# Kernel tuning notes

Hardware: AMD Instinct MI355X
Metric: run time of the kernel (lower is better)

## Reference

```python
import jax, jax.numpy as jnp
from jax import lax
import numpy as np

D_MODEL = 1024
BATCH = 8
SEQ = 2048
DEPTH = 1
DEC_BATCH = 128
DEC_SEQ = 1
PAST_LEN = 8192
PAGE_SIZE = 128

MLA_HEADS = 8
MLA_NOPE = 64
MLA_ROPE = 32
MLA_VDIM = 64
MLA_Q_RANK = 256
MLA_KV_RANK = 128
MLA_SCALE = (MLA_NOPE + MLA_ROPE) ** -0.5
ROPE_THETA = 10000.0
Q_BLOCK = 128
GLA_HEADS = 4
GLA_DK = 64
GLA_DV = 128
GLA_GATE_RANK = 16
GLA_TAU = 16.0
GLA_CHUNK = 64

MLA_WIDTH = MLA_HEADS * MLA_VDIM
GLA_WIDTH = GLA_HEADS * GLA_DV
MIX_WIDTH = MLA_WIDTH + GLA_WIDTH
IN_SPLITS = (MLA_Q_RANK, MLA_KV_RANK, MLA_ROPE, MLA_WIDTH, GLA_HEADS * GLA_DK, GLA_HEADS * GLA_DK, GLA_WIDTH, GLA_GATE_RANK, GLA_WIDTH)
IN_WIDTH = MLA_Q_RANK + MLA_KV_RANK + MLA_ROPE + MLA_WIDTH + 2 * GLA_HEADS * GLA_DK + GLA_WIDTH + GLA_GATE_RANK + GLA_WIDTH
DEEPNORM_ALPHA = (2 * DEPTH) ** 0.25
DEEPNORM_BETA = (8 * DEPTH) ** -0.25
NORM_EPS = 1e-6


F32 = jnp.float32


def rms_norm(x, g):
    xf = x.astype(F32)
    y = xf * lax.rsqrt(jnp.mean(xf * xf, axis=-1, keepdims=True) + NORM_EPS)
    return (y * g.astype(F32)).astype(x.dtype)


def layer_norm(x, g, b):
    xf = x.astype(F32)
    mu = jnp.mean(xf, axis=-1, keepdims=True)
    var = jnp.mean(jnp.square(xf - mu), axis=-1, keepdims=True)
    y = (xf - mu) * lax.rsqrt(var + NORM_EPS)
    return (y * g.astype(F32) + b.astype(F32)).astype(x.dtype)


def rope_cos_sin(pos):
    inv = ROPE_THETA ** (-jnp.arange(0, MLA_ROPE, 2, dtype=F32) / MLA_ROPE)
    ang = pos.astype(F32)[:, None] * inv[None, :]
    return jnp.cos(ang), jnp.sin(ang)


def apply_rope(x, cos, sin):
    half = MLA_ROPE // 2
    xf = x.astype(F32)
    x1, x2 = xf[..., :half], xf[..., half:]
    return jnp.concatenate([x1 * cos - x2 * sin, x2 * cos + x1 * sin], axis=-1).astype(x.dtype)


def ada_modulation(c, w_ada, b_ada):
    mod = jax.nn.silu(c) @ w_ada + b_ada
    shift, scale, gate = jnp.split(mod, 3, axis=-1)
    return shift, scale, gate


def project(h, cos, sin, w_in, q_norm_g, w_uq, kv_norm_g, w_gate_up, b_gate):
    B, S = h.shape[0], h.shape[1]
    z = h @ w_in
    offs = [int(o) for o in np.cumsum(IN_SPLITS)[:-1]]
    cq, ckv, kr, g_mla, gq, gk, gv, glr, g_gla = jnp.split(z, offs, axis=-1)
    q = (rms_norm(cq, q_norm_g) @ w_uq).reshape(B, S, MLA_HEADS, MLA_NOPE + MLA_ROPE)
    q_nope = q[..., :MLA_NOPE]
    q_rope = apply_rope(q[..., MLA_NOPE:], cos[:, None, :], sin[:, None, :])
    ckv = rms_norm(ckv, kv_norm_g)
    kr = apply_rope(kr, cos, sin)
    gla_q = gq.reshape(B, S, GLA_HEADS, GLA_DK) * (GLA_DK ** -0.5)
    gla_k = gk.reshape(B, S, GLA_HEADS, GLA_DK)
    gla_v = gv.reshape(B, S, GLA_HEADS, GLA_DV)
    log_a = jax.nn.log_sigmoid((glr @ w_gate_up + b_gate).astype(F32)) / GLA_TAU
    log_a = log_a.reshape(B, S, GLA_HEADS, GLA_DK)
    return q_nope, q_rope, ckv, kr, g_mla, gla_q, gla_k, gla_v, log_a, g_gla


def mla_prompt(q_nope, q_rope, ckv, kr, w_uk, w_uv):
    B, S = q_nope.shape[0], q_nope.shape[1]
    k_nope = jnp.einsum('bsr,rhn->bshn', ckv, w_uk)
    v = jnp.einsum('bsr,rhv->bshv', ckv, w_uv)
    nb = S // Q_BLOCK
    qn_b = q_nope.reshape(B, nb, Q_BLOCK, MLA_HEADS, MLA_NOPE).transpose(1, 0, 2, 3, 4)
    qr_b = q_rope.reshape(B, nb, Q_BLOCK, MLA_HEADS, MLA_ROPE).transpose(1, 0, 2, 3, 4)
    key_pos = jnp.arange(S)

    def block(args):
        i, qn, qr = args
        s = jnp.einsum('bqhn,bkhn->bhqk', qn, k_nope) + jnp.einsum('bqhp,bkp->bhqk', qr, kr)
        s = s.astype(F32) * MLA_SCALE
        q_pos = i * Q_BLOCK + jnp.arange(Q_BLOCK)
        s = jnp.where(key_pos[None, :] <= q_pos[:, None], s, -jnp.inf)
        p = jax.nn.softmax(s, axis=-1).astype(v.dtype)
        return jnp.einsum('bhqk,bkhv->bqhv', p, v)

    o = lax.map(block, (jnp.arange(nb), qn_b, qr_b))
    return o.transpose(1, 0, 2, 3, 4).reshape(B, S, MLA_HEADS, MLA_VDIM)


def mla_sample(q_nope, q_rope, ckv_new, kr_new, cache_lat, cache_kr, page_table, w_uk, w_uv):
    Bd, Sd = q_nope.shape[0], q_nope.shape[1]
    lat_past = cache_lat[page_table].reshape(Bd, -1, MLA_KV_RANK)
    kr_past = cache_kr[page_table].reshape(Bd, -1, MLA_ROPE)
    q_lat = jnp.einsum('bshn,rhn->bshr', q_nope, w_uk)
    s_past = jnp.einsum('bshr,btr->bhst', q_lat, lat_past) + jnp.einsum('bshp,btp->bhst', q_rope, kr_past)
    s_new = jnp.einsum('bshr,btr->bhst', q_lat, ckv_new) + jnp.einsum('bshp,btp->bhst', q_rope, kr_new)
    causal = jnp.tril(jnp.ones((Sd, Sd), dtype=bool))
    s_new = jnp.where(causal, s_new.astype(F32), -jnp.inf)
    s = jnp.concatenate([s_past.astype(F32), s_new], axis=-1) * MLA_SCALE
    lat_all = jnp.concatenate([lat_past, ckv_new], axis=1)
    p = jax.nn.softmax(s, axis=-1).astype(lat_all.dtype)
    o_lat = jnp.einsum('bhst,btr->bshr', p, lat_all)
    return jnp.einsum('bshr,rhv->bshv', o_lat, w_uv)


def gla_chunked(q, k, v, log_a):
    B, S = q.shape[0], q.shape[1]
    nc = S // GLA_CHUNK

    def to_chunks(t):
        d = t.shape[-1]
        return t.astype(F32).reshape(B, nc, GLA_CHUNK, GLA_HEADS, d).transpose(1, 0, 3, 2, 4)

    xs = (to_chunks(q), to_chunks(k), to_chunks(v), to_chunks(log_a))
    causal = jnp.tril(jnp.ones((GLA_CHUNK, GLA_CHUNK), dtype=bool))

    def step(state, inp):
        qc, kc, vc, gc = inp
        b = jnp.cumsum(gc, axis=2)
        o_inter = jnp.einsum('bhcd,bhde->bhce', qc * jnp.exp(b), state)
        diff = b[:, :, :, None, :] - b[:, :, None, :, :]
        dec = jnp.exp(jnp.where(causal[None, None, :, :, None], diff, -jnp.inf))
        att = jnp.einsum('bhid,bhjd,bhijd->bhij', qc, kc, dec)
        o_intra = jnp.einsum('bhij,bhje->bhie', att, vc)
        b_last = b[:, :, -1:, :]
        new_state = jnp.exp(b_last[:, :, 0, :])[..., None] * state + jnp.einsum('bhcd,bhce->bhde', kc * jnp.exp(b_last - b), vc)
        return new_state, o_inter + o_intra

    s0 = jnp.zeros((B, GLA_HEADS, GLA_DK, GLA_DV), F32)
    s_fin, o = lax.scan(step, s0, xs)
    o = o.transpose(1, 0, 3, 2, 4).reshape(B, S, GLA_HEADS, GLA_DV)
    return o.astype(v.dtype), s_fin.astype(v.dtype)


def gla_recurrent(q, k, v, log_a, state0):
    xs = tuple(t.astype(F32).transpose(1, 0, 2, 3) for t in (q, k, v, log_a))

    def step(state, inp):
        qt, kt, vt, gt = inp
        state = jnp.exp(gt)[..., None] * state + kt[..., None] * vt[..., None, :]
        return state, jnp.einsum('bhd,bhde->bhe', qt, state)

    s_fin, o = lax.scan(step, state0.astype(F32), xs)
    return o.transpose(1, 0, 2, 3).astype(v.dtype), s_fin.astype(state0.dtype)


def finish(x, mla_o, gla_o, g_mla, g_gla, gla_norm_g, w_out, gate_c, ln_g, ln_b):
    B, S = x.shape[0], x.shape[1]
    mla = mla_o.reshape(B, S, MLA_WIDTH) * jax.nn.silu(g_mla)
    gla = rms_norm(gla_o, gla_norm_g).reshape(B, S, GLA_WIDTH) * jax.nn.silu(g_gla)
    sub = jnp.concatenate([mla, gla], axis=-1) @ w_out
    return layer_norm(DEEPNORM_ALPHA * x + gate_c[:, None, :] * sub, ln_g, ln_b)


def setup_inputs(seed: int = 0) -> dict:
    key = jax.random.key(seed)
    ks = jax.random.split(key, 24)
    n_pages = PAST_LEN // PAGE_SIZE
    n_used = DEC_BATCH * n_pages
    n_phys = n_used + max(1, n_used // 4)
    nrm = jax.random.normal
    page_table = jax.random.permutation(ks[0], n_phys)[:n_used].reshape(DEC_BATCH, n_pages).astype(jnp.int32)
    return {
        "x_prompt": nrm(ks[1], (BATCH, SEQ, D_MODEL), F32),
        "x_sample": nrm(ks[2], (DEC_BATCH, DEC_SEQ, D_MODEL), F32),
        "cache_kv_latent": nrm(ks[3], (DEPTH, n_phys, PAGE_SIZE, MLA_KV_RANK), F32),
        "cache_k_rope": nrm(ks[4], (DEPTH, n_phys, PAGE_SIZE, MLA_ROPE), F32),
        "state_gla": nrm(ks[5], (DEPTH, DEC_BATCH, GLA_HEADS, GLA_DK, GLA_DV), F32),
        "page_table": page_table,
        "c_prompt": nrm(ks[6], (BATCH, D_MODEL), F32),
        "c_sample": nrm(ks[7], (DEC_BATCH, D_MODEL), F32),
        "w_ada": nrm(ks[8], (DEPTH, D_MODEL, 3 * D_MODEL), F32) * (0.5 * D_MODEL ** -0.5),
        "b_ada": nrm(ks[9], (DEPTH, 3 * D_MODEL), F32) * 0.02,
        "w_in": nrm(ks[10], (DEPTH, D_MODEL, IN_WIDTH), F32) * D_MODEL ** -0.5,
        "q_norm_g": 1.0 + 0.01 * nrm(ks[11], (DEPTH, MLA_Q_RANK), F32),
        "w_uq": nrm(ks[12], (DEPTH, MLA_Q_RANK, MLA_HEADS * (MLA_NOPE + MLA_ROPE)), F32) * MLA_Q_RANK ** -0.5,
        "kv_norm_g": 1.0 + 0.01 * nrm(ks[13], (DEPTH, MLA_KV_RANK), F32),
        "w_uk": nrm(ks[14], (DEPTH, MLA_KV_RANK, MLA_HEADS, MLA_NOPE), F32) * MLA_KV_RANK ** -0.5,
        "w_uv": nrm(ks[15], (DEPTH, MLA_KV_RANK, MLA_HEADS, MLA_VDIM), F32) * MLA_KV_RANK ** -0.5,
        "w_gate_up": nrm(ks[16], (DEPTH, GLA_GATE_RANK, GLA_HEADS * GLA_DK), F32) * GLA_GATE_RANK ** -0.5,
        "b_gate": nrm(ks[17], (DEPTH, GLA_HEADS * GLA_DK), F32) * 0.02,
        "gla_norm_g": 1.0 + 0.01 * nrm(ks[18], (DEPTH, GLA_HEADS, GLA_DV), F32),
        "w_out": nrm(ks[19], (DEPTH, MIX_WIDTH, D_MODEL), F32) * (MIX_WIDTH ** -0.5 * DEEPNORM_BETA),
        "ln_g": 1.0 + 0.01 * nrm(ks[20], (DEPTH, D_MODEL), F32),
        "ln_b": 0.01 * nrm(ks[21], (DEPTH, D_MODEL), F32),
    }


def reference(x_prompt, x_sample, cache_kv_latent, cache_k_rope, state_gla, page_table, c_prompt, c_sample,
              w_ada, b_ada, w_in, q_norm_g, w_uq, kv_norm_g, w_uk, w_uv, w_gate_up, b_gate, gla_norm_g,
              w_out, ln_g, ln_b):
    cos_p, sin_p = rope_cos_sin(jnp.arange(x_prompt.shape[1], dtype=jnp.int32))
    past_len = page_table.shape[1] * PAGE_SIZE
    cos_s, sin_s = rope_cos_sin(past_len + jnp.arange(x_sample.shape[1], dtype=jnp.int32))
    xp, xs = x_prompt, x_sample
    lat_p, kr_p, st_p, lat_s, kr_s, st_s = [], [], [], [], [], []
    for l in range(DEPTH):
        shift, scale, gate = ada_modulation(c_prompt, w_ada[l], b_ada[l])
        h = xp * (1.0 + scale[:, None, :]) + shift[:, None, :]
        qn, qr, ckv, kr, g_mla, gq, gk, gv, la, g_gla = project(h, cos_p, sin_p, w_in[l], q_norm_g[l], w_uq[l], kv_norm_g[l], w_gate_up[l], b_gate[l])
        mla_o = mla_prompt(qn, qr, ckv, kr, w_uk[l], w_uv[l])
        gla_o, s_fin = gla_chunked(gq, gk, gv, la)
        xp = finish(xp, mla_o, gla_o, g_mla, g_gla, gla_norm_g[l], w_out[l], gate, ln_g[l], ln_b[l])
# ... rest of the reference not shown
```

## Files before the change

### kernel.hip

```cpp
#include <hip/hip_runtime.h>
#include <cstdint>
#include <cstdio>

typedef __bf16 bf16x8 __attribute__((ext_vector_type(8)));
typedef __bf16 bf16x4 __attribute__((ext_vector_type(4)));
typedef __bf16 bf16x2 __attribute__((ext_vector_type(2)));
typedef float f32x16 __attribute__((ext_vector_type(16)));
typedef float f32x4 __attribute__((ext_vector_type(4)));
typedef float f32x2 __attribute__((ext_vector_type(2)));
typedef unsigned u32x4 __attribute__((ext_vector_type(4)));
typedef unsigned u32x2 __attribute__((ext_vector_type(2)));

#define NTHR 512
#define N_LAUNCHES 1
#define REP_PH (-1)
#define LDS_BYTES 143360
#define LDS_BASE 256

constexpr int DM = 1024, SEQ = 2048, NB = 8, NTOK = 16384, NDEC = 128, RT = NTOK + NDEC;
constexpr int NPAGES = 64;
constexpr float NORM_EPS = 1e-6f;
constexpr float LOG2E = 1.4426950408889634f;
constexpr float QSCALE = 0.10206207261596577f * 1.4426950408889634f;
constexpr float DN_ALPHA = 1.189207115002721f;
// ... 639 lines not shown
#pragma unroll
            for (int m = 0; m < 2; ++m)
#pragma unroll
                for (int g = 0; g < 4; ++g) {
                    const int tok = 32 * m + l31;
                    if (!is_s) {
                        *(u32x2*)(Q + (size_t)tok * 96 + 32 * j + 8 * g + 4 * hh) = pk4(q[m][4 * g] * QSCALE, q[m][4 * g + 1] * QSCALE, q[m][4 * g + 2] * QSCALE, q[m][4 * g + 3] * QSCALE);
                    } else if (j == 2) {
                        *(u32x2*)(QLR + ((size_t)(srow0 + tok) * 8 + h) * 160 + 128 + 8 * g + 4 * hh) = pk4(q[m][4 * g] * QSCALE, q[m][4 * g + 1] * QSCALE, q[m][4 * g + 2] * QSCALE, q[m][4 * g + 3] * QSCALE);
                    } else {
                        *(u32x2*)(Z + tok * ZS + qoff + (32 * j + 8 * g + 4 * hh) * 2) = pk4(q[m][4 * g], q[m][4 * g + 1], q[m][4 * g + 2], q[m][4 * g + 3]);
                    }
                }
        }
        if (is_s) {
            asm volatile("s_waitcnt lgkmcnt(0)" ::: "memory");
            const __bf16* wukb = (const __bf16*)(p.ws + WS_WUKB);
#pragma unroll 1
            for (int rt = 0; rt < 4; ++rt) {
                f32x16 ql[2];
#pragma unroll
                for (int m = 0; m < 2; ++m)
#pragma unroll
                    for (int r = 0; r < 16; ++r) ql[m][r] = 0.f;
#pragma unroll
                for (int ks = 0; ks < 4; ++ks) {
                    const bf16x8 b0 = *(const bf16x8*)(Z + l31 * ZS + qoff + (16 * ks + 8 * hh) * 2);
                    const bf16x8 b1 = *(const bf16x8*)(Z + (32 + l31) * ZS + qoff + (16 * ks + 8 * hh) * 2);
                    const bf16x8 a = *(const bf16x8*)(wukb + ((size_t)(32 * rt + l31) * 8 + h) * 64 + 16 * ks + 8 * hh);
                    ql[0] = mfma32(a, b0, ql[0]); ql[1] = mfma32(a, b1, ql[1]);
                }
#pragma unroll
                for (int m = 0; m < 2; ++m)
#pragma unroll
                    for (int g = 0; g < 4; ++g)
                        *(u32x2*)(QLR + ((size_t)(srow0 + 32 * m + l31) * 8 + h) * 160 + 32 * rt + 8 * g + 4 * hh) =
                            pk4(ql[m][4 * g] * QSCALE, ql[m][4 * g + 1] * QSCALE, ql[m][4 * g + 2] * QSCALE, ql[m][4 * g + 3] * QSCALE);
            }
        }
    }
    if (!is_s) {
        const u32x4* wkvf = (const u32x4*)(p.ws + WS_WKVF);
        __bf16* KN = (__bf16*)(p.ws + WS_KN);
        __bf16* VT = (__bf16*)(p.ws + WS_VT);
#pragma unroll 1
        for (int pp = 0; pp < 2; ++pp) {
            const int nt0 = 4 * w + 2 * pp;
            zero_acc(acc);
            if (w < 4) {
                gemm_2x2<8, true>(wkvf + (size_t)nt0 * 8 * 64, Z + 1024, ZS, lane, acc);
                const int hd = nt0 >> 1;
                store_nat<0>(acc, KN + ((size_t)(b * 8 + hd) * 2048 + s0) * 64, 64, 0, lane);
            } else {
                gemm_2x2<8, false>(wkvf + (size_t)nt0 * 8 * 64, Z + 1024, ZS, lane, acc);
                const int hd = (nt0 - 16) >> 1;
                store_tr(acc, VT, b * 8 + hd, 2, 0, s0, lane);
            }
        }
    }
    __syncthreads();
}

constexpr int KST = 208, VST = 144;
constexpr int KBUF = 64 * KST, VBUF = 8192;

__device__ void p2_attn(const Params& p, int bh, int qb, unsigned char* lds) {
    int tid = threadIdx.x; asm volatile("" : "+v"(tid));
    const int lane = tid & 63, w = tid >> 6, l31 = lane & 31, hh = lane >> 5;
    const int b = bh >> 3, h = bh & 7;
    const __bf16* Q = (const __bf16*)(p.ws + WS_Q) + (size_t)bh * 2048 * 96;
    const __bf16* KN = (const __bf16*)(p.ws + WS_KN) + (size_t)bh * 2048 * 64;
    const __bf16* KR = (const __bf16*)(p.ws + WS_KR) + (size_t)b * 2048 * 32;
    const __bf16* VT = (const __bf16*)(p.ws + WS_VT) + (size_t)bh * 64 * 2048;
    unsigned char* Kb = lds + LDS_BASE;
    unsigned char* Vb = Kb + 2 * KBUF;
    const int qrow0 = qb * 256 + 32 * w, qi = qrow0 + l31;
    bf16x8 qf[6];
#pragma unroll
    for (int ks = 0; ks < 6; ++ks) qf[ks] = *(const bf16x8*)(Q + (size_t)qi * 96 + 16 * ks + 8 * hh);
    f32x16 o[2];
#pragma unroll
    for (int d = 0; d < 2; ++d)
#pragma unroll
        for (int r = 0; r < 16; ++r) o[d][r] = 0.f;
    float m = -1e30f, l = 0.f;
    const int nkt = (qb + 1) * 4;
    const int key_k = tid >> 3, ch_k = tid & 7, key_r = tid >> 2, ch_r = tid & 3;
    u32x4 kA, rA = {0u, 0u, 0u, 0u}, vA, kB, rB = {0u, 0u, 0u, 0u}, vB;
#define ATT_LOAD(kx, rx, vx, jt_) do { const int jc_ = ((jt_) < nkt) ? (jt_) : (nkt - 1); const int k0_ = 64 * jc_; \
        kx = *(const u32x4*)(KN + (size_t)(k0_ + key_k) * 64 + 8 * ch_k); \
        if (tid < 256) rx = *(const u32x4*)(KR + (size_t)(k0_ + key_r) * 32 + 8 * ch_r); \
        vx = *(const u32x4*)(VT + (size_t)jc_ * 4096 + (size_t)tid * 8); } while (0)
#define ATT_STORE(kx, rx, vx, buf_) do { unsigned char* kn_ = Kb + (buf_) * KBUF; unsigned char* vn_ = Vb + (buf_) * VBUF; \
        *(u32x4*)(kn_ + key_k * KST + ch_k * 16) = kx; \
        if (tid < 256) *(u32x4*)(kn_ + key_r * KST + 128 + ch_r * 16) = rx; \
        *(u32x4*)(vn_ + tid * 16) = vx; } while (0)
#define ATT_COMPUTE(j_, cur_) do { \
        const unsigned char* kb = Kb + (cur_) * KBUF; \
        const unsigned char* vb = Vb + (cur_) * VBUF; \
        _Pragma("unroll") for (int sub = 0; sub < 2; ++sub) { \
            const int key_lo = 64 * (j_) + 32 * sub; \
            if (key_lo <= qrow0 + 31) { \
                f32x16 s; \
                _Pragma("unroll") for (int r = 0; r < 16; ++r) s[r] = 0.f; \
                _Pragma("unroll") for (int ks = 0; ks < 6; ++ks) { \
                    const bf16x8 kf = *(const bf16x8*)(kb + (32 * sub + l31) * KST + (16 * ks + 8 * hh) * 2); \
                    s = mfma32(kf, qf[ks], s); } \
                if (key_lo + 31 > qrow0) { \
                    _Pragma("unroll") for (int r = 0; r < 16; ++r) { const int key = key_lo + (r & 3) + 8 * (r >> 2) + 4 * hh; if (key > qi) s[r] = -1e30f; } } \
                float mx = s[0]; \
                _Pragma("unroll") for (int r = 1; r < 16; ++r) mx = fmaxf(mx, s[r]); \
                mx = fmaxf(mx, __shfl_xor(mx, 32)); \
                const float mn = fmaxf(m, mx), alpha = ex2(m - mn); \
                m = mn; \
                float ps = 0.f; \
                _Pragma("unroll") for (int r = 0; r < 16; ++r) { s[r] = ex2(s[r] - mn); ps += s[r]; } \
                l = l * alpha + ps; \
                _Pragma("unroll") for (int d = 0; d < 2; ++d) _Pragma("unroll") for (int r = 0; r < 16; ++r) o[d][r] *= alpha; \
                _Pragma("unroll") for (int sk = 0; sk < 2; ++sk) { \
                    bf16x8 pf; \
                    _Pragma("unroll") for (int e = 0; e < 8; ++e) pf[e] = (__bf16)s[8 * sk + e]; \
                    _Pragma("unroll") for (int d = 0; d < 2; ++d) { \
                        const bf16x8 vf = *(const bf16x8*)(vb + ((2 * sub + sk) * 2 + d) * 1024 + lane * 16); \
                        o[d] = mfma32(vf, pf, o[d]); } } } } } while (0)
    ATT_LOAD(kA, rA, vA, 0);
    ATT_LOAD(kB, rB, vB, 1);
    ATT_STORE(kA, rA, vA, 0);
    ATT_LOAD(kA, rA, vA, 2);
    __syncthreads();
    for (int j = 0; j < nkt; j += 2) {
        ATT_COMPUTE(j, 0);
        ATT_STORE(kB, rB, vB, 1);
        ATT_LOAD(kB, rB, vB, j + 3);
        __syncthreads();
        ATT_COMPUTE(j + 1, 1);
        ATT_STORE(kA, rA, vA, 0);
        ATT_LOAD(kA, rA, vA, j + 4);
        __syncthreads();
    }
#undef ATT_LOAD
#undef ATT_STORE
#undef ATT_COMPUTE
    const float lt = l + __shfl_xor(l, 32);
    const float inv = 1.f / lt;
    __bf16* AO = (__bf16*)(p.ws + WS_AO) + ((size_t)b * 2048 + qi) * 512 + h * 64;
#pragma unroll
    for (int d = 0; d < 2; ++d)
#pragma unroll
        for (int g = 0; g < 4; ++g)
            *(u32x2*)(AO + 32 * d + 8 * g + 4 * hh) = pk4(o[d][4 * g] * inv, o[d][4 * g + 1] * inv, o[d][4 * g + 2] * inv, o[d][4 * g + 3] * inv);
}

constexpr int DVS = 80;
constexpr int DW_BYTES = 128 * DVS + 16 * DVS;
__device__ __forceinline__ f32x4 mfma16(bf16x8 a, bf16x8 b, f32x4 c) { return __builtin_amdgcn_mfma_f32_16x16x32_bf16(a, b, c, 0, 0, 0); }
__device__ void p2_decode(const Params& p, int bs, int split, unsigned char* lds) {
    int tid = threadIdx.x; asm volatile("" : "+v"(tid));
    const int lane = tid & 63, w = tid >> 6, l15 = lane & 15, q4 = lane >> 4;
    unsigned char* QF = lds + LDS_BASE;
    unsigned char* WV = QF + 5120 + w * DW_BYTES;
    unsigned char* WP = WV + 128 * DVS;
    const __bf16* QLR = (const __bf16*)(p.ws + WS_QLR);
    const int pg0 = split * 16 + 2 * w;
    const int phys0 = p.page_table[bs * NPAGES + pg0], phys1 = p.page_table[bs * NPAGES + pg0 + 1];
    u32x2 qlo = {0u, 0u}, qhi = {0u, 0u};
    if (tid < 320) {
        const int ks = tid >> 6, ln = tid & 63, hd = ln & 15, qq = ln >> 4;
        if (hd < 8) {
            qlo = *(const u32x2*)(QLR + ((size_t)bs * 8 + hd) * 160 + 32 * ks + 4 * qq);
            qhi = *(const u32x2*)(QLR + ((size_t)bs * 8 + hd) * 160 + 32 * ks + 16 + 4 * qq);
        }
    }
    f32x4 o[8];
#pragma unroll
    for (int t = 0; t < 8; ++t) o[t] = (f32x4){0.f, 0.f, 0.f, 0.f};
    float m = -1e30f, l = 0.f;
    f32x4 raw[2][10];
#define DEC_ISSUE(tt_) do { const int phys_ = ((tt_) >> 2) ? phys1 : phys0; \
        _Pragma("unroll") for (int j = 0; j < 2; ++j) { const int pos_ = ((tt_) & 3) * 32 + 16 * j + l15; \
            const float* lp_ = p.cache_lat + ((size_t)phys_ * 128 + pos_) * 128 + 4 * q4; \
            const float* kp_ = p.cache_kr + ((size_t)phys_ * 128 + pos_) * 32 + 4 * q4; \
            _Pragma("unroll") for (int ks = 0; ks < 4; ++ks) { raw[j][2 * ks] = *(const f32x4*)(lp_ + 32 * ks); raw[j][2 * ks + 1] = *(const f32x4*)(lp_ + 32 * ks + 16); } \
            raw[j][8] = *(const f32x4*)(kp_); raw[j][9] = *(const f32x4*)(kp_ + 16); } } while (0)
    DEC_ISSUE(0);
    if (tid < 320) { u32x4 v; v.x = qlo.x; v.y = qlo.y; v.z = qhi.x; v.w = qhi.y; *(u32x4*)(QF + tid * 16) = v; }
    __syncthreads();
#pragma unroll 1
    for (int tt = 0; tt < 8; ++tt) {
        f32x4 s[2];
#pragma unroll
        for (int j = 0; j < 2; ++j) {
            s[j] = (f32x4){0.f, 0.f, 0.f, 0.f};
#pragma unroll
            for (int ks = 0; ks < 5; ++ks) {
                const bf16x8 kf = cvt8(raw[j][2 * ks], raw[j][2 * ks + 1]);
                const bf16x8 qf = *(const bf16x8*)(QF + (ks * 64 + lane) * 16);
                s[j] = mfma16(kf, qf, s[j]);
                if (ks < 4) {
#pragma unroll
                    for (int e = 0; e < 8; ++e) {
                        const int d = 32 * ks + 16 * (e >> 2) + 4 * q4 + (e & 3);
                        *(__bf16*)(WV + d * DVS + (16 * j + l15) * 2) = kf[e];
                    }
                }
            }
        }
        asm volatile("" ::: "memory");
        DEC_ISSUE(tt < 7 ? tt + 1 : 7);
        float mx = fmaxf(fmaxf(fmaxf(s[0][0], s[0][1]), fmaxf(s[0][2], s[0][3])), fmaxf(fmaxf(s[1][0], s[1][1]), fmaxf(s[1][2], s[1][3])));
        mx = fmaxf(mx, __shfl_xor(mx, 16)); mx = fmaxf(mx, __shfl_xor(mx, 32));
        const float mn = fmaxf(m, mx), alpha = ex2(m - mn);
        m = mn;
        float ps = 0.f;
#pragma unroll
        for (int j = 0; j < 2; ++j)
#pragma unroll
            for (int r = 0; r < 4; ++r) { s[j][r] = ex2(s[j][r] - mn); ps += s[j][r]; }
        l = l * alpha + ps;
#pragma unroll
        for (int t = 0; t < 8; ++t) o[t] *= alpha;
#pragma unroll
        for (int j = 0; j < 2; ++j) *(u32x2*)(WP + l15 * DVS + (16 * j + 4 * q4) * 2) = pk4(s[j][0], s[j][1], s[j][2], s[j][3]);
        asm volatile("s_waitcnt lgkmcnt(0)" ::: "memory");
        {
            const bf16x8 pf = *(const bf16x8*)(WP + l15 * DVS + 8 * q4 * 2);
#pragma unroll
            for (int t = 0; t < 8; ++t) {
                const bf16x8 vf = *(const bf16x8*)(WV + (16 * t + l15) * DVS + 8 * q4 * 2);
                o[t] = mfma16(vf, pf, o[t]);
            }
        }
        asm volatile("s_waitcnt lgkmcnt(0)" ::: "memory");
    }
#undef DEC_ISSUE
    float lt = l + __shfl_xor(l, 16); lt += __shfl_xor(lt, 32);
    __syncthreads();
    float* MG = (float*)(lds + LDS_BASE);
    if (l15 < 8) {
        float* rec = MG + (w * 8 + l15) * 132;
        if (q4 == 0) { rec[0] = m; rec[1] = lt; }
#pragma unroll
        for (int t = 0; t < 8; ++t) *(f32x4*)(rec + 4 + 16 * t + 4 * q4) = o[t];
    }
    __syncthreads();
    {
        const int hd = tid >> 6, r2 = 2 * (tid & 63);
        float M = -1e30f;
#pragma unroll
        for (int ww = 0; ww < 8; ++ww) M = fmaxf(M, MG[(ww * 8 + hd) * 132]);
        float L = 0.f, o0 = 0.f, o1 = 0.f;
#pragma unroll
        for (int ww = 0; ww < 8; ++ww) {
            const float* rec = MG + (ww * 8 + hd) * 132;
            const float wt = ex2(rec[0] - M);
            L = fmaf(wt, rec[1], L); o0 = fmaf(wt, rec[4 + r2], o0); o1 = fmaf(wt, rec[5 + r2], o1);
        }
        float* dp = (float*)(p.ws + WS_DPART) + ((size_t)(bs * 4 + split) * 8 + hd) * 132;
        if ((tid & 63) == 0) { dp[0] = M; dp[1] = L; }
        f32x2 ov = {o0, o1};
        *(f32x2*)(dp + 4 + r2) = ov;
    }
    __syncthreads();
}

__device__ void p2_scan(const Params& p, int bh) {
    int tid = threadIdx.x; asm volatile("" : "+v"(tid));
    const int lane = tid & 63, w = tid >> 6, l31 = lane & 31, hh = lane >> 5;
    const int dkt = w & 1, dvt = w >> 1;
    const float* BT = (const float*)(p.ws + WS_BT) + (size_t)bh * 64 * 2048;
    const __bf16* GKT = (const __bf16*)(p.ws + WS_GKT) + (size_t)bh * 64 * 2048;
    const __bf16* GVT = (const __bf16*)(p.ws + WS_GVT) + (size_t)bh * 128 * 2048;
    const float* BL = (const float*)(p.ws + WS_BL) + (size_t)bh * 32 * 64;
    __bf16* ST2 = (__bf16*)(p.ws + WS_ST2) + (size_t)bh * 32 * 128 * 64;
    const int dkA = 32 * dkt + l31, dvB = 32 * dvt + l31;
    f32x16 S;
#pragma unroll
    for (int r = 0; r < 16; ++r) S[r] = 0.f;
    float decN[16], blN; u32x4 kN[4]; f32x4 b0N[4], b1N[4]; bf16x8 vN[4];
#define SCAN_LOAD(c_) do { \
        _Pragma("unroll") for (int r = 0; r < 16; ++r) decN[r] = BL[(c_) * 64 + 32 * dkt + (r & 3) + 8 * (r >> 2) + 4 * hh]; \
        blN = BL[(c_) * 64 + dkA]; \
        _Pragma("unroll") for (int ks = 0; ks < 4; ++ks) { const size_t k16 = (size_t)(c_) * 4 + ks; \
            kN[ks] = *(const u32x4*)(GKT + ((k16 * 2 + dkt) * 64 + lane) * 8); \
            b0N[ks] = *(const f32x4*)(BT + ((k16 * 2 + dkt) * 64 + lane) * 8); b1N[ks] = *(const f32x4*)(BT + ((k16 * 2 + dkt) * 64 + lane) * 8 + 4); \
            vN[ks] = *(const bf16x8*)(GVT + ((k16 * 4 + dvt) * 64 + lane) * 8); } \
    } while (0)
    SCAN_LOAD(0);
#pragma unroll 1
    for (int c = 0; c < 32; ++c) {
        float dec[16]; u32x4 kC[4]; f32x4 b0C[4], b1C[4]; bf16x8 vC[4];
        const float blast = blN;
#pragma unroll
        for (int r = 0; r < 16; ++r) dec[r] = decN[r];
#pragma unroll
        for (int ks = 0; ks < 4; ++ks) { kC[ks] = kN[ks]; b0C[ks] = b0N[ks]; b1C[ks] = b1N[ks]; vC[ks] = vN[ks]; }
        SCAN_LOAD(c + 1);
        __builtin_amdgcn_sched_barrier(0);
#pragma unroll
        for (int g = 0; g < 4; ++g)
            *(u32x2*)(ST2 + ((size_t)c * 128 + dvB) * 64 + 32 * dkt + 8 * g + 4 * hh) = pk4(S[4 * g], S[4 * g + 1], S[4 * g + 2], S[4 * g + 3]);
#pragma unroll
        for (int r = 0; r < 16; ++r) S[r] *= __expf(dec[r]);
#pragma unroll
        for (int ks = 0; ks < 4; ++ks) {
            float kv[8]; unpack8(kC[ks], kv);
            bf16x8 ka;
#pragma unroll
            for (int e = 0; e < 4; ++e) { ka[e] = (__bf16)(kv[e] * __expf(blast - b0C[ks][e])); ka[4 + e] = (__bf16)(kv[4 + e] * __expf(blast - b1C[ks][e])); }
            S = mfma32(ka, vC[ks], S);
        }
        __builtin_amdgcn_sched_barrier(0);
    }
#undef SCAN_LOAD
    float* stp = p.out + OUT_STP + (size_t)bh * 64 * 128;
#pragma unroll
    for (int r = 0; r < 16; ++r) {
        const int dkr = 32 * dkt + (r & 3) + 8 * (r >> 2) + 4 * hh;
        stp[(size_t)dkr * 128 + dvB] = S[r];
    }
}

__device__ void p2_glarec(const Params& p, int bs, unsigned char* lds) {
    int tid = threadIdx.x; asm volatile("" : "+v"(tid));
    float* sq = (float*)(lds + LDS_BASE); float* sk = sq + 256; float* se = sk + 256;
    const __bf16* GQ = (const __bf16*)(p.ws + WS_GQ) + (size_t)(NTOK + bs) * 256;
    const __bf16* GK = (const __bf16*)(p.ws + WS_GK) + (size_t)(NTOK + bs) * 256;
    const float* LAB = (const float*)(p.ws + WS_LAB) + (size_t)(NTOK + bs) * 256;
    if (tid < 256) { sq[tid] = (float)GQ[tid]; sk[tid] = (float)GK[tid]; se[tid] = __expf(LAB[tid]); }
    __syncthreads();
    const int h = tid >> 7, dv = tid & 127;
    const float v = (float)((const __bf16*)(p.ws + WS_GV))[(size_t)(NTOK + bs) * 512 + h * 128 + dv];
    const float* s0 = p.state_gla + ((size_t)(bs * 4 + h) * 64) * 128 + dv;
    float* s1 = p.out + OUT_STS + ((size_t)(bs * 4 + h) * 64) * 128 + dv;
    float o = 0.f;
#pragma unroll 8
    for (int dk = 0; dk < 64; ++dk) {
        const float ns = se[h * 64 + dk] * s0[(size_t)dk * 128] + sk[h * 64 + dk] * v;
        s1[(size_t)dk * 128] = ns;
        o = fmaf(sq[h * 64 + dk], ns, o);
    }
    ((float*)(p.ws + WS_GLAOS))[(size_t)(bs * 4 + h) * 128 + dv] = o;
    __syncthreads();
}

__device__ __forceinline__ void p3_outproj(const Params& p, int it, unsigned char* lds);
__device__ void p3_stripe(const Params& p, int it, unsigned char* lds) {
    int tid = threadIdx.x; asm volatile("" : "+v"(tid));
    const int lane = tid & 63, w = tid >> 6, l31 = lane & 31, hh = lane >> 5;
    const bool is_s = it >= 512;
    const int srow0 = is_s ? (it - 512) * 32 : 0;
    const int st = it >> 1, half = it & 1;
    const int tok0 = is_s ? NTOK + srow0 : st * 64 + 32 * half;
    const int b = st >> 5, c = st & 31, s0 = c * 64;
    unsigned char* A = lds + LDS_BASE;
    const __bf16* GM = (const __bf16*)(p.ws + WS_GM);
    const __bf16* GG = (const __bf16*)(p.ws + WS_GG);
    if (!is_s) {
        const __bf16* AO = (const __bf16*)(p.ws + WS_AO);
        const int h = w >> 1, dvh = w & 1, bh = b * 4 + h;
        const int ti = 32 * half + l31;
        const size_t trow = (size_t)(st * 64 + ti);
        const __bf16* GQ = (const __bf16*)(p.ws + WS_GQ);
        const __bf16* GK = (const __bf16*)(p.ws + WS_GK);
        const float* LAB = (const float*)(p.ws + WS_LAB);
        const __bf16* GVT = (const __bf16*)(p.ws + WS_GVT) + (size_t)bh * 128 * 2048;
        const __bf16* ST2 = (const __bf16*)(p.ws + WS_ST2) + ((size_t)bh * 32 + c) * 128 * 64;
        bf16x8 qf[4], kf0[4], vf0[2][2];
        {
            u32x4 av[4], gv[4];
            u32x4 qr[4], kr[4]; f32x4 qb0[4], qb1[4], kb0[4], kb1[4];
            const size_t jrow = (size_t)(st * 64 + l31);
#pragma unroll
            for (int i = 0; i < 4; ++i) {
                const int idx = i * NTHR + tid, row = idx >> 6, ch = idx & 63;
                av[i] = *(const u32x4*)(AO + (size_t)(tok0 + row) * 512 + 8 * ch);
                gv[i] = *(const u32x4*)(GM + (size_t)(tok0 + row) * 512 + 8 * ch);
            }
#pragma unroll
            for (int ks = 0; ks < 4; ++ks) {
                const int dk0 = h * 64 + 16 * ks + 8 * hh;
                qr[ks] = *(const u32x4*)(GQ + trow * 256 + dk0);
                qb0[ks] = *(const f32x4*)(LAB + trow * 256 + dk0); qb1[ks] = *(const f32x4*)(LAB + trow * 256 + dk0 + 4);
                kr[ks] = *(const u32x4*)(GK + jrow * 256 + dk0);
                kb0[ks] = *(const f32x4*)(LAB + jrow * 256 + dk0); kb1[ks] = *(const f32x4*)(LAB + jrow * 256 + dk0 + 4);
            }
#pragma unroll
            for (int sk = 0; sk < 2; ++sk)
#pragma unroll
                for (int t = 0; t < 2; ++t) vf0[sk][t] = *(const bf16x8*)(GVT + ((((size_t)(s0 >> 4) + sk) * 4 + 2 * dvh + t) * 64 + lane) * 8);
            __builtin_amdgcn_sched_barrier(0);
#pragma unroll
            for (int i = 0; i < 4; ++i) {
                const int idx = i * NTHR + tid, row = idx >> 6, ch = idx & 63;
                float af[8], gf[8]; unpack8(av[i], af); unpack8(gv[i], gf);
                u32x4 o; o.x = pk2(af[0] * gf[0], af[1] * gf[1]); o.y = pk2(af[2] * gf[2], af[3] * gf[3]); o.z = pk2(af[4] * gf[4], af[5] * gf[5]); o.w = pk2(af[6] * gf[6], af[7] * gf[7]);
                *(u32x4*)(A + row * XS + ch * 16) = o;
            }
#pragma unroll
            for (int ks = 0; ks < 4; ++ks) {
                float qv[8], kv[8]; unpack8(qr[ks], qv); unpack8(kr[ks], kv);
#pragma unroll
                for (int e = 0; e < 4; ++e) {
                    qf[ks][e] = (__bf16)(qv[e] * __expf(qb0[ks][e])); qf[ks][4 + e] = (__bf16)(qv[4 + e] * __expf(qb1[ks][e]));
                    kf0[ks][e] = (__bf16)(kv[e] * __expf(-kb0[ks][e])); kf0[ks][4 + e] = (__bf16)(kv[4 + e] * __expf(-kb1[ks][e]));
                }
            }
        }
        bf16x8 sf[4][2], vf1[2][2]; u32x4 kr1[4]; f32x4 kb10[4], kb11[4], gn[2][4]; u32x2 gg[2][4];
        {
            const size_t jrow1 = (size_t)(st * 64 + 32 + l31);
#pragma unroll
            for (int ks = 0; ks < 4; ++ks) {
                const int dk0 = h * 64 + 16 * ks + 8 * hh;
#pragma unroll
                for (int t = 0; t < 2; ++t) sf[ks][t] = *(const bf16x8*)(ST2 + (size_t)(32 * (2 * dvh + t) + l31) * 64 + 16 * ks + 8 * hh);
                kr1[ks] = *(const u32x4*)(GK + jrow1 * 256 + dk0);
                kb10[ks] = *(const f32x4*)(LAB + jrow1 * 256 + dk0); kb11[ks] = *(const f32x4*)(LAB + jrow1 * 256 + dk0 + 4);
            }
#pragma unroll
            for (int sk = 0; sk < 2; ++sk)
#pragma unroll
                for (int t = 0; t < 2; ++t) vf1[sk][t] = *(const bf16x8*)(GVT + ((((size_t)(s0 >> 4) + 2 + sk) * 4 + 2 * dvh + t) * 64 + lane) * 8);
#pragma unroll
            for (int t = 0; t < 2; ++t)
#pragma unroll
                for (int g = 0; g < 4; ++g) {
                    const int dv = 32 * (2 * dvh + t) + 8 * g + 4 * hh;
                    gn[t][g] = *(const f32x4*)(p.gla_norm_g + h * 128 + dv);
                    gg[t][g] = *(const u32x2*)(GG + trow * 512 + h * 128 + dv);
                }
        }
        __builtin_amdgcn_sched_barrier(0);
        f32x16 o[2];
#pragma unroll
        for (int t = 0; t < 2; ++t)
#pragma unroll
            for (int r = 0; r < 16; ++r) o[t][r] = 0.f;
        {
            f32x16 att;
#pragma unroll
            for (int r = 0; r < 16; ++r) att[r] = 0.f;
#pragma unroll
            for (int ks = 0; ks < 4; ++ks) att = mfma32(kf0[ks], qf[ks], att);
            if (half == 0) {
#pragma unroll
                for (int r = 0; r < 16; ++r) { const int j = (r & 3) + 8 * (r >> 2) + 4 * hh; if (j > l31) att[r] = 0.f; }
            }
#pragma unroll
            for (int sk = 0; sk < 2; ++sk) {
                bf16x8 pf;
#pragma unroll
                for (int e = 0; e < 8; ++e) pf[e] = (__bf16)att[8 * sk + e];
#pragma unroll
                for (int t = 0; t < 2; ++t) o[t] = mfma32(vf0[sk][t], pf, o[t]);
            }
        }
        __builtin_amdgcn_sched_barrier(0);
        if (half == 1) {
            f32x16 att;
#pragma unroll
            for (int r = 0; r < 16; ++r) att[r] = 0.f;
#pragma unroll
            for (int ks = 0; ks < 4; ++ks) {
                float kv[8]; unpack8(kr1[ks], kv);
                bf16x8 kf;
#pragma unroll
                for (int e = 0; e < 4; ++e) { kf[e] = (__bf16)(kv[e] * __expf(-kb10[ks][e])); kf[4 + e] = (__bf16)(kv[4 + e] * __expf(-kb11[ks][e])); }
                att = mfma32(kf, qf[ks], att);
            }
#pragma unroll
            for (int r = 0; r < 16; ++r) { const int j = (r & 3) + 8 * (r >> 2) + 4 * hh; if (j > l31) att[r] = 0.f; }
#pragma unroll
            for (int sk = 0; sk < 2; ++sk) {
                bf16x8 pf;
#pragma unroll
                for (int e = 0; e < 8; ++e) pf[e] = (__bf16)att[8 * sk + e];
#pragma unroll
                for (int t = 0; t < 2; ++t) o[t] = mfma32(vf1[sk][t], pf, o[t]);
            }
        }
#pragma unroll
        for (int ks = 0; ks < 4; ++ks)
#pragma unroll
            for (int t = 0; t < 2; ++t) o[t] = mfma32(sf[ks][t], qf[ks], o[t]);
        float ss = 0.f;
#pragma unroll
        for (int t = 0; t < 2; ++t)
#pragma unroll
            for (int r = 0; r < 16; ++r) ss = fmaf(o[t][r], o[t][r], ss);
        ss += __shfl_xor(ss, 32);
        float* SSX = (float*)(lds + LDS_BASE + 64 * XS);
        if (hh == 0) SSX[w * 32 + l31] = ss;
        __syncthreads();
        ss += SSX[(w ^ 1) * 32 + l31];
        const float inv = rsqrtf(ss * (1.f / 128.f) + NORM_EPS);
#pragma unroll
        for (int t = 0; t < 2; ++t)
#pragma unroll
            for (int g = 0; g < 4; ++g) {
                const int dv = 32 * (2 * dvh + t) + 8 * g + 4 * hh;
                *(u32x2*)(A + l31 * XS + (512 + h * 128 + dv) * 2) =
                    pk4(o[t][4 * g] * inv * gn[t][g][0] * bflo(gg[t][g].x), o[t][4 * g + 1] * inv * gn[t][g][1] * bfhi(gg[t][g].x),
                        o[t][4 * g + 2] * inv * gn[t][g][2] * bflo(gg[t][g].y), o[t][4 * g + 3] * inv * gn[t][g][3] * bfhi(gg[t][g].y));
            }
    }
    __syncthreads();
    p3_outproj(p, it, lds);
}

__device__ __forceinline__ void p3_outproj(const Params& p, int it, unsigned char* lds) {
    int tid = threadIdx.x; asm volatile("" : "+v"(tid));
    const int lane = tid & 63, w = tid >> 6, l31 = lane & 31, hh = lane >> 5;
    const bool is_s = it >= 512;
    const int srow0 = is_s ? (it - 512) * 32 : 0;
    const int st = it >> 1, half = it & 1, b = st >> 5;
    unsigned char* A = lds + LDS_BASE;
    const u32x4* woutf = (const u32x4*)(p.ws + WS_WOUTF);
    const float* mod = (const float*)(p.ws + WS_MOD);
    float s1 = 0.f, s2 = 0.f;
    const size_t row0 = is_s ? (size_t)srow0 : (size_t)st * 64 + 32 * half;
    const float* xb0 = (is_s ? p.x_sample : p.x_prompt) + (row0 + l31) * 1024 + 64 * w + 4 * hh;
    const float* gb0 = mod + (size_t)(is_s ? (8 + srow0 + l31) : b) * 3072 + 2048 + 64 * w + 4 * hh;
    float* yb0 = p.out + (is_s ? OUT_YS : OUT_YP) + (row0 + l31) * 1024 + 64 * w + 4 * hh;
    f32x16 vacc[2][2];
#pragma unroll
    for (int q = 0; q < 2; ++q) {
        f32x16 acc[2];
#pragma unroll
        for (int nt = 0; nt < 2; ++nt)
#pragma unroll
            for (int r = 0; r < 16; ++r) acc[nt][r] = 0.f;
        {
            const unsigned char* x0 = A + l31 * XS + hh * 16;
            const u32x4* w0 = woutf + (size_t)(w + 8 * q) * 2 * 64 * 64 + lane;
            const u32x4* w1 = w0 + 64 * 64;
            u32x4 ra[8], rb[8];
#pragma unroll
            for (int u = 0; u < 8; ++u) { ra[u] = w0[u * 64]; rb[u] = w1[u * 64]; }
            bf16x8 b0 = *(const bf16x8*)(x0);
#pragma unroll 1
            for (int k0 = 0; k0 < 64; k0 += 8) {
#pragma unroll
                for (int u = 0; u < 8; ++u) {
                    const int ks = k0 + u;
                    const bf16x8 nb0 = *(const bf16x8*)(x0 + (ks + 1) * 32);
                    const bf16x8 a0 = __builtin_bit_cast(bf16x8, ra[u]), a1 = __builtin_bit_cast(bf16x8, rb[u]);
                    ra[u] = w0[(ks + 8) * 64]; rb[u] = w1[(ks + 8) * 64];
                    __builtin_amdgcn_sched_barrier(0);
                    acc[0] = mfma32(a0, b0, acc[0]); acc[1] = mfma32(a1, b0, acc[1]);
                    __builtin_amdgcn_sched_barrier(0);
                    b0 = nb0;
                }
            }
        }
        f32x4 xv[2][4], gt[2][4];
#pragma unroll
        for (int nt = 0; nt < 2; ++nt)
#pragma unroll
            for (int g = 0; g < 4; ++g) {
                const int off = 512 * q + 32 * nt + 8 * g;
                xv[nt][g] = *(const f32x4*)(xb0 + off);
                gt[nt][g] = *(const f32x4*)(gb0 + off);
            }
        __builtin_amdgcn_sched_barrier(0);
#pragma unroll
        for (int nt = 0; nt < 2; ++nt)
#pragma unroll
            for (int g = 0; g < 4; ++g)
#pragma unroll
                for (int i = 0; i < 4; ++i) {
                    const float v = DN_ALPHA * xv[nt][g][i] + gt[nt][g][i] * acc[nt][4 * g + i];
                    vacc[q][nt][4 * g + i] = v;
                    s1 += v; s2 = fmaf(v, v, s2);
                }
        __builtin_amdgcn_sched_barrier(0);
    }
    float* LNP = (float*)(lds + LDS_BASE + 64 * XS);
    s1 += __shfl_xor(s1, 32); s2 += __shfl_xor(s2, 32);
    __syncthreads();
    if (hh == 0) { LNP[(w * 32 + l31) * 2] = s1; LNP[(w * 32 + l31) * 2 + 1] = s2; }
    __syncthreads();
    float mean, rstd;
    {
        float a = 0.f, bq = 0.f;
#pragma unroll
        for (int ww = 0; ww < 8; ++ww) { a += LNP[(ww * 32 + l31) * 2]; bq += LNP[(ww * 32 + l31) * 2 + 1]; }
        mean = a * (1.f / 1024.f);
        const float var = fmaxf(bq * (1.f / 1024.f) - mean * mean, 0.f);
        rstd = rsqrtf(var + NORM_EPS);
    }
    const float* lgb = p.ln_g + 64 * w + 4 * hh;
    const float* lbb = p.ln_b + 64 * w + 4 * hh;
#pragma unroll
    for (int q = 0; q < 2; ++q) {
        f32x4 lg[2][4], lb[2][4];
#pragma unroll
        for (int nt = 0; nt < 2; ++nt)
#pragma unroll
            for (int g = 0; g < 4; ++g) {
                const int off = 512 * q + 32 * nt + 8 * g;
                lg[nt][g] = *(const f32x4*)(lgb + off); lb[nt][g] = *(const f32x4*)(lbb + off);
            }
        __builtin_amdgcn_sched_barrier(0);
#pragma unroll
        for (int nt = 0; nt < 2; ++nt)
#pragma unroll
            for (int g = 0; g < 4; ++g) {
                const int off = 512 * q + 32 * nt + 8 * g;
                f32x4 y;
#pragma unroll
                for (int i = 0; i < 4; ++i) y[i] = (vacc[q][nt][4 * g + i] - mean) * rstd * lg[nt][g][i] + lb[nt][g][i];
                *(f32x4*)(yb0 + off) = y;
            }
        __builtin_amdgcn_sched_barrier(0);
    }
    __syncthreads();
}


__device__ void p3s_arows(const Params& p, int k, unsigned char* lds) {
    int tid = threadIdx.x; asm volatile("" : "+v"(tid));
    const int lane = tid & 63, w = tid >> 6, l31 = lane & 31, hh = lane >> 5;
    const int r0 = 8 * k, h = w;
    const __bf16* QLR = (const __bf16*)(p.ws + WS_QLR);
    const float* DP = (const float*)(p.ws + WS_DPART);
    const float* lat_s = p.out + OUT_LATS;
    const float* kr_s = p.out + OUT_KRS;
    const __bf16* GM = (const __bf16*)(p.ws + WS_GM);
    const __bf16* GG = (const __bf16*)(p.ws + WS_GG);
    __bf16* AS = (__bf16*)(p.ws + WS_AS);
    unsigned char* OL = lds + LDS_BASE + w * 2304;
#pragma unroll 1
    for (int q0 = 0; q0 < 8; q0 += 4) {
        float qa[4], qb[4], qc[4], la[4], lb2[4], kc[4], mi[4][4], li[4][4];
        f32x2 ln[4], ov[4][4];
#pragma unroll
        for (int u = 0; u < 4; ++u) {
            const int bs = r0 + q0 + u;
            const __bf16* ql = QLR + ((size_t)bs * 8 + h) * 160;
            qa[u] = (float)ql[lane]; qb[u] = (float)ql[64 + lane]; qc[u] = (float)ql[128 + (lane & 31)];
            la[u] = lat_s[(size_t)bs * 128 + lane]; lb2[u] = lat_s[(size_t)bs * 128 + 64 + lane]; kc[u] = kr_s[(size_t)bs * 32 + (lane & 31)];
            ln[u] = *(const f32x2*)(lat_s + (size_t)bs * 128 + 2 * lane);
#pragma unroll
            for (int sp = 0; sp < 4; ++sp) {
                const float* d = DP + ((size_t)(bs * 4 + sp) * 8 + h) * 132;
                mi[u][sp] = d[0]; li[u][sp] = d[1]; ov[u][sp] = *(const f32x2*)(d + 4 + 2 * lane);
            }
        }
        __builtin_amdgcn_sched_barrier(0);
#pragma unroll
        for (int u = 0; u < 4; ++u) {
            float part = qa[u] * la[u] + qb[u] * lb2[u];
            if (lane < 32) part += qc[u] * kc[u];
            const float sn = wave_sum(part);
            float M = sn;
#pragma unroll
            for (int sp = 0; sp < 4; ++sp) M = fmaxf(M, mi[u][sp]);
            const float wn = ex2(sn - M);
            float L = wn, o0 = wn * ln[u][0], o1 = wn * ln[u][1];
#pragma unroll
            for (int sp = 0; sp < 4; ++sp) {
                const float wt = ex2(mi[u][sp] - M);
                L = fmaf(wt, li[u][sp], L); o0 = fmaf(wt, ov[u][sp][0], o0); o1 = fmaf(wt, ov[u][sp][1], o1);
            }
            const float inv = __builtin_amdgcn_rcpf(L);
            *(unsigned*)(OL + (q0 + u) * 288 + 4 * lane) = pk2(o0 * inv, o1 * inv);
        }
    }
    asm volatile("s_waitcnt lgkmcnt(0)" ::: "memory");
    {
        const __bf16* wuvt = (const __bf16*)(p.ws + WS_WUVT);
        f32x16 mo[2];
#pragma unroll
        for (int vt = 0; vt < 2; ++vt)
#pragma unroll
            for (int r = 0; r < 16; ++r) mo[vt][r] = 0.f;
        bf16x8 ob[8], wa[2][8];
        const int tk = (l31 < 8) ? l31 : 7;
#pragma unroll
        for (int ks = 0; ks < 8; ++ks) {
            ob[ks] = *(const bf16x8*)(OL + tk * 288 + (16 * ks + 8 * hh) * 2);
            wa[0][ks] = *(const bf16x8*)(wuvt + ((size_t)h * 64 + l31) * 128 + 16 * ks + 8 * hh);
            wa[1][ks] = *(const bf16x8*)(wuvt + ((size_t)h * 64 + 32 + l31) * 128 + 16 * ks + 8 * hh);
        }
        __builtin_amdgcn_sched_barrier(0);
#pragma unroll
        for (int ks = 0; ks < 8; ++ks)
#pragma unroll
            for (int vt = 0; vt < 2; ++vt) mo[vt] = mfma32(wa[vt][ks], ob[ks], mo[vt]);
        if (l31 < 8) {
#pragma unroll
            for (int vt = 0; vt < 2; ++vt)
#pragma unroll
                for (int g = 0; g < 4; ++g) {
                    const int v = 32 * vt + 8 * g + 4 * hh;
                    const u32x2 gm = *(const u32x2*)(GM + (size_t)(NTOK + r0 + l31) * 512 + h * 64 + v);
                    *(u32x2*)(AS + (size_t)(r0 + l31) * 1024 + h * 64 + v) =
                        pk4(mo[vt][4 * g] * bflo(gm.x), mo[vt][4 * g + 1] * bfhi(gm.x), mo[vt][4 * g + 2] * bflo(gm.y), mo[vt][4 * g + 3] * bfhi(gm.y));
                }
        }
    }
    {
        const float* GLAOS = (const float*)(p.ws + WS_GLAOS);
        f32x2 ov[4], gn[4]; unsigned gg[4];
#pragma unroll
        for (int u = 0; u < 4; ++u) {
            const int pr = w * 4 + u, t = pr >> 2, hg = pr & 3, bs = r0 + t;
            ov[u] = *(const f32x2*)(GLAOS + ((size_t)bs * 4 + hg) * 128 + 2 * lane);
            gn[u] = *(const f32x2*)(p.gla_norm_g + hg * 128 + 2 * lane);
            gg[u] = *(const unsigned*)(GG + (size_t)(NTOK + bs) * 512 + hg * 128 + 2 * lane);
        }
        __builtin_amdgcn_sched_barrier(0);
#pragma unroll
        for (int u = 0; u < 4; ++u) {
            const int pr = w * 4 + u, t = pr >> 2, hg = pr & 3, bs = r0 + t;
            const float ss = wave_sum(ov[u][0] * ov[u][0] + ov[u][1] * ov[u][1]);
// ... 215 lines not shown
```

Baseline: 604.7 us.

## Stage decode KV tiles in swizzled LDS image and read V via transpose loads

```diff
diff --git a/kernel.hip b/kernel.hip
--- a/kernel.hip
+++ b/kernel.hip
@@ -815,61 +815,67 @@
 }
 
 constexpr int DVS = 80;
-constexpr int DW_BYTES = 128 * DVS + 16 * DVS;
+constexpr int DW_BYTES = 8192 + 32 * DVS + 16 * DVS;
+typedef short s16x4 __attribute__((ext_vector_type(4)));
 __device__ __forceinline__ f32x4 mfma16(bf16x8 a, bf16x8 b, f32x4 c) { return __builtin_amdgcn_mfma_f32_16x16x32_bf16(a, b, c, 0, 0, 0); }
+__device__ __forceinline__ s16x4 lds_tr16(const unsigned char* q) { return __builtin_amdgcn_ds_read_tr16_b64_v4i16((LAS s16x4*)q); }
 __device__ void p2_decode(const Params& p, int bs, int split, unsigned char* lds) {
     int tid = threadIdx.x; asm volatile("" : "+v"(tid));
     const int lane = tid & 63, w = tid >> 6, l15 = lane & 15, q4 = lane >> 4;
-    unsigned char* QF = lds + LDS_BASE;
-    unsigned char* WV = QF + 5120 + w * DW_BYTES;
-    unsigned char* WP = WV + 128 * DVS;
+    unsigned char* IMG = lds + LDS_BASE + w * DW_BYTES;
+    unsigned char* KRI = IMG + 8192;
+    unsigned char* WP = KRI + 32 * DVS;
     const __bf16* QLR = (const __bf16*)(p.ws + WS_QLR);
     const int pg0 = split * 16 + 2 * w;
     const int phys0 = p.page_table[bs * NPAGES + pg0], phys1 = p.page_table[bs * NPAGES + pg0 + 1];
-    u32x2 qlo = {0u, 0u}, qhi = {0u, 0u};
-    if (tid < 320) {
-        const int ks = tid >> 6, ln = tid & 63, hd = ln & 15, qq = ln >> 4;
-        if (hd < 8) {
-            qlo = *(const u32x2*)(QLR + ((size_t)bs * 8 + hd) * 160 + 32 * ks + 4 * qq);
-            qhi = *(const u32x2*)(QLR + ((size_t)bs * 8 + hd) * 160 + 32 * ks + 16 + 4 * qq);
-        }
-    }
+    f32x4 raw[20];
+#define DEC_ISSUE(tt_) do { const int phys_ = ((tt_) >> 2) ? phys1 : phys0; \
+        const float* lp_ = p.cache_lat + ((size_t)phys_ * 128 + ((tt_) & 3) * 32) * 128 + 4 * lane; \
+        const float* kp_ = p.cache_kr + ((size_t)phys_ * 128 + ((tt_) & 3) * 32) * 32 + 4 * lane; \
+        _Pragma("unroll") for (int i = 0; i < 16; ++i) raw[i] = *(const f32x4*)(lp_ + 256 * i); \
+        _Pragma("unroll") for (int i = 0; i < 4; ++i) raw[16 + i] = *(const f32x4*)(kp_ + 256 * i); } while (0)
+    DEC_ISSUE(0);
+    bf16x8 qf[5];
+#pragma unroll
+    for (int ks = 0; ks < 5; ++ks) {
+        u32x4 v = *(const u32x4*)(QLR + ((size_t)bs * 8 + (l15 & 7)) * 160 + 32 * ks + 8 * q4);
+        if (l15 >= 8) v = (u32x4){0u, 0u, 0u, 0u};
+        qf[ks] = __builtin_bit_cast(bf16x8, v);
+    }
+    const int hi = lane >> 5;
+    const int W0 = 256 * hi + 16 * (((lane & 31) >> 1) ^ (hi << 2)) + 8 * (lane & 1);
+    const int KW0 = (lane >> 3) * DVS + 8 * (lane & 7);
+    const int RB0 = 256 * l15 + 16 * (q4 ^ (l15 >> 2)) + 64 * (l15 & 3);
+    const int TQ = l15 >> 2, TP = lane & 3;
+    const int T00 = 256 * (8 * q4 + TQ) + 16 * ((TP >> 1) ^ ((TQ << 2) | ((2 * q4) & 3))) + 8 * (TP & 1);
+    const int T01 = 256 * (8 * q4 + 4 + TQ) + 16 * ((TP >> 1) ^ ((TQ << 2) | ((2 * q4 + 1) & 3))) + 8 * (TP & 1);
     f32x4 o[8];
 #pragma unroll
     for (int t = 0; t < 8; ++t) o[t] = (f32x4){0.f, 0.f, 0.f, 0.f};
     float m = -1e30f, l = 0.f;
-    f32x4 raw[2][10];
-#define DEC_ISSUE(tt_) do { const int phys_ = ((tt_) >> 2) ? phys1 : phys0; \
-        _Pragma("unroll") for (int j = 0; j < 2; ++j) { const int pos_ = ((tt_) & 3) * 32 + 16 * j + l15; \
-            const float* lp_ = p.cache_lat + ((size_t)phys_ * 128 + pos_) * 128 + 4 * q4; \
-            const float* kp_ = p.cache_kr + ((size_t)phys_ * 128 + pos_) * 32 + 4 * q4; \
-            _Pragma("unroll") for (int ks = 0; ks < 4; ++ks) { raw[j][2 * ks] = *(const f32x4*)(lp_ + 32 * ks); raw[j][2 * ks + 1] = *(const f32x4*)(lp_ + 32 * ks + 16); } \
-            raw[j][8] = *(const f32x4*)(kp_); raw[j][9] = *(const f32x4*)(kp_ + 16); } } while (0)
-    DEC_ISSUE(0);
-    if (tid < 320) { u32x4 v; v.x = qlo.x; v.y = qlo.y; v.z = qhi.x; v.w = qhi.y; *(u32x4*)(QF + tid * 16) = v; }
-    __syncthreads();
 #pragma unroll 1
     for (int tt = 0; tt < 8; ++tt) {
+#pragma unroll
+        for (int i = 0; i < 16; ++i) {
+            const int ci = (((2 * i) & 3) << 2) | ((i >> 1) & 3);
+            *(u32x2*)(IMG + 512 * i + (W0 ^ (ci << 4))) = pk4(raw[i][0], raw[i][1], raw[i][2], raw[i][3]);
+        }
+#pragma unroll
+        for (int i = 0; i < 4; ++i) *(u32x2*)(KRI + 8 * i * DVS + KW0) = pk4(raw[16 + i][0], raw[16 + i][1], raw[16 + i][2], raw[16 + i][3]);
+        asm volatile("" ::: "memory");
+        DEC_ISSUE(tt < 7 ? tt + 1 : 7);
         f32x4 s[2];
 #pragma unroll
         for (int j = 0; j < 2; ++j) {
             s[j] = (f32x4){0.f, 0.f, 0.f, 0.f};
 #pragma unroll
-            for (int ks = 0; ks < 5; ++ks) {
-                const bf16x8 kf = cvt8(raw[j][2 * ks], raw[j][2 * ks + 1]);
-                const bf16x8 qf = *(const bf16x8*)(QF + (ks * 64 + lane) * 16);
-                s[j] = mfma16(kf, qf, s[j]);
-                if (ks < 4) {
-#pragma unroll
-                    for (int e = 0; e < 8; ++e) {
-                        const int d = 32 * ks + 16 * (e >> 2) + 4 * q4 + (e & 3);
-                        *(__bf16*)(WV + d * DVS + (16 * j + l15) * 2) = kf[e];
-                    }
-                }
-            }
-        }
-        asm volatile("" ::: "memory");
-        DEC_ISSUE(tt < 7 ? tt + 1 : 7);
+            for (int ks = 0; ks < 4; ++ks) {
+                const bf16x8 kf = *(const bf16x8*)(IMG + 4096 * j + (RB0 ^ (ks << 6)));
+                s[j] = mfma16(kf, qf[ks], s[j]);
+            }
+            const bf16x8 kf = *(const bf16x8*)(KRI + (16 * j + l15) * DVS + 16 * q4);
+            s[j] = mfma16(kf, qf[4], s[j]);
+        }
         float mx = fmaxf(fmaxf(fmaxf(s[0][0], s[0][1]), fmaxf(s[0][2], s[0][3])), fmaxf(fmaxf(s[1][0], s[1][1]), fmaxf(s[1][2], s[1][3])));
         mx = fmaxf(mx, __shfl_xor(mx, 16)); mx = fmaxf(mx, __shfl_xor(mx, 32));
         const float mn = fmaxf(m, mx), alpha = ex2(m - mn);
@@ -884,16 +890,16 @@
         for (int t = 0; t < 8; ++t) o[t] *= alpha;
 #pragma unroll
         for (int j = 0; j < 2; ++j) *(u32x2*)(WP + l15 * DVS + (16 * j + 4 * q4) * 2) = pk4(s[j][0], s[j][1], s[j][2], s[j][3]);
-        asm volatile("s_waitcnt lgkmcnt(0)" ::: "memory");
         {
             const bf16x8 pf = *(const bf16x8*)(WP + l15 * DVS + 8 * q4 * 2);
 #pragma unroll
             for (int t = 0; t < 8; ++t) {
-                const bf16x8 vf = *(const bf16x8*)(WV + (16 * t + l15) * DVS + 8 * q4 * 2);
-                o[t] = mfma16(vf, pf, o[t]);
-            }
-        }
-        asm volatile("s_waitcnt lgkmcnt(0)" ::: "memory");
+                const s16x4 v0 = lds_tr16(IMG + (T00 ^ (t << 5))), v1 = lds_tr16(IMG + (T01 ^ (t << 5)));
+                typedef short s16x8 __attribute__((ext_vector_type(8)));
+                const s16x8 vv = {v0[0], v0[1], v0[2], v0[3], v1[0], v1[1], v1[2], v1[3]};
+                o[t] = mfma16(__builtin_bit_cast(bf16x8, vv), pf, o[t]);
+            }
+        }
     }
 #undef DEC_ISSUE
     float lt = l + __shfl_xor(l, 16); lt += __shfl_xor(lt, 32);
@@ -1193,6 +1199,7 @@
         for (int nt = 0; nt < 2; ++nt)
 #pragma unroll
             for (int r = 0; r < 16; ++r) acc[nt][r] = 0.f;
+        f32x4 xv[2][4];
         {
             const unsigned char* x0 = A + l31 * XS + hh * 16;
             const u32x4* w0 = woutf + (size_t)(w + 8 * q) * 2 * 64 * 64 + lane;
@@ -1200,6 +1207,9 @@
             u32x4 ra[8], rb[8];
 #pragma unroll
             for (int u = 0; u < 8; ++u) { ra[u] = w0[u * 64]; rb[u] = w1[u * 64]; }
+#pragma unroll
+            for (int g = 0; g < 4; ++g) xv[0][g] = *(const f32x4*)(xb0 + 512 * q + 8 * g);
+            const float xtouch = xb0[512 * q + 32];
             bf16x8 b0 = *(const bf16x8*)(x0);
 #pragma unroll 1
             for (int k0 = 0; k0 < 64; k0 += 8) {
@@ -1215,16 +1225,15 @@
                     b0 = nb0;
                 }
             }
-        }
-        f32x4 xv[2][4], gt[2][4];
+            asm volatile("" :: "v"(xtouch));
+        }
+        f32x4 gt[2][4];
 #pragma unroll
         for (int nt = 0; nt < 2; ++nt)
 #pragma unroll
-            for (int g = 0; g < 4; ++g) {
-                const int off = 512 * q + 32 * nt + 8 * g;
-                xv[nt][g] = *(const f32x4*)(xb0 + off);
-                gt[nt][g] = *(const f32x4*)(gb0 + off);
-            }
+            for (int g = 0; g < 4; ++g) gt[nt][g] = *(const f32x4*)(gb0 + 512 * q + 32 * nt + 8 * g);
+#pragma unroll
+        for (int g = 0; g < 4; ++g) xv[1][g] = *(const f32x4*)(xb0 + 512 * q + 32 + 8 * g);
         __builtin_amdgcn_sched_barrier(0);
 #pragma unroll
         for (int nt = 0; nt < 2; ++nt)
```

Result: faster. 590.1 us (-2.4%).
